# Kernel tuning notes

Measured on AMD Instinct MI355X. Metric: run time of the kernel, lower is better.

Reference implementation:

```python
"""Hybrid autoregressive decoder trunk of DEPTH layers.

Each layer:
  h = RMSNorm(x)
  one combined input projection of h -> [rnn_x | rnn_y | conv_B | conv_C | conv_x | gate_rnn | gate_conv]
  branch A (Griffin recurrent block): gelu(rnn_y) * RG-LRU(causal_conv4(rnn_x))
  branch B (short gated conv):         conv_B * causal_conv3(conv_C * conv_x)
  merge: sigmoid(gate_rnn) * A + sigmoid(gate_conv) * B, one output projection, residual add
  x = x + SwiGLU(RMSNorm(x))
  x = x + sigmoid(RMSNorm(x) @ W_pg) * (p[i] @ W_ple)      (per-layer input embedding)
Final RMSNorm.

Inputs: x (BATCH, SEQ, D_MODEL), p (DEPTH, BATCH, SEQ, PLE_DIM), per-layer weights
stacked on a leading DEPTH axis. Output: (BATCH, SEQ, D_MODEL).
"""
import jax, jax.numpy as jnp
from jax import lax
import numpy as np

D_MODEL = 1024
BATCH = 4
SEQ = 8192
DEPTH = 4

D_RNN = D_MODEL
RG_HEADS = 4
RG_BLOCK = D_RNN // RG_HEADS
RG_C = 8.0
CONV4_WIDTH = 4
D_CONV = D_MODEL
CONV3_WIDTH = 3
D_FF = ((8 * D_MODEL + 3 * 256 - 1) // (3 * 256)) * 256
PLE_DIM = 256
EPS = 1e-6
IN_SPLITS = (D_RNN, D_RNN, D_CONV, D_CONV, D_CONV, D_MODEL, D_MODEL)
W_IN = sum(IN_SPLITS)
IN_OFFSETS = tuple(int(v) for v in np.cumsum(IN_SPLITS)[:-1])


def rmsnorm(x, g):
    xf = x.astype(jnp.float32)
    y = xf * lax.rsqrt(jnp.mean(xf * xf, axis=-1, keepdims=True) + EPS)
    return (y * g.astype(jnp.float32)).astype(x.dtype)


def causal_depthwise_conv(x, w):
    k_w = w.shape[0]
    t = x.shape[1]
    xp = jnp.pad(x, ((0, 0), (k_w - 1, 0), (0, 0)))
    y = xp[:, 0:t] * w[0]
    for k in range(1, k_w):
        y = y + xp[:, k:k + t] * w[k]
    return y


def block_diag_linear(x, w, b):
    bsz, t, _ = x.shape
    xh = x.reshape(bsz, t, RG_HEADS, RG_BLOCK)
    y = jnp.einsum("bthi,hij->bthj", xh, w) + b
    return y.reshape(bsz, t, RG_HEADS * RG_BLOCK)


def rg_lru(x, w_r, b_r, w_i, b_i, lam):
    r = jax.nn.sigmoid(block_diag_linear(x, w_r, b_r).astype(jnp.float32))
    i = jax.nn.sigmoid(block_diag_linear(x, w_i, b_i).astype(jnp.float32))
    log_a = -RG_C * r * jax.nn.softplus(-lam.astype(jnp.float32))
    a = jnp.exp(log_a)
    mult = jnp.sqrt(-jnp.expm1(2.0 * log_a))
    u = mult * (i * x.astype(jnp.float32))

    def step(h, au):
        a_t, u_t = au
        h = a_t * h + u_t
        return h, h

    h0 = jnp.zeros((x.shape[0], x.shape[2]), jnp.float32)
    _, hs = lax.scan(step, h0, (jnp.swapaxes(a, 0, 1), jnp.swapaxes(u, 0, 1)))
    return jnp.swapaxes(hs, 0, 1).astype(x.dtype)


def hybrid_layer(x, p_i, g_mix, w_in, conv4_w, conv4_b, w_rg_r, b_rg_r, w_rg_i, b_rg_i,
                 lru_lambda, conv3_w, w_out, g_ffn, w_gate_up, w_down, g_ple, w_ple_gate, w_ple):
    h = rmsnorm(x, g_mix)
    z = h @ w_in
    rnn_x, rnn_y, conv_b, conv_c, conv_x, gate_rnn, gate_conv = jnp.split(z, IN_OFFSETS, axis=-1)
    rnn_x = causal_depthwise_conv(rnn_x, conv4_w) + conv4_b
    y_rnn = jax.nn.gelu(rnn_y) * rg_lru(rnn_x, w_rg_r, b_rg_r, w_rg_i, b_rg_i, lru_lambda)
    y_conv = conv_b * causal_depthwise_conv(conv_c * conv_x, conv3_w)
    merged = jax.nn.sigmoid(gate_rnn) * y_rnn + jax.nn.sigmoid(gate_conv) * y_conv
    x = x + merged @ w_out
    h = rmsnorm(x, g_ffn)
    g, u = jnp.split(h @ w_gate_up, 2, axis=-1)
    x = x + (jax.nn.silu(g) * u) @ w_down
    gate = jax.nn.sigmoid(rmsnorm(x, g_ple) @ w_ple_gate)
    x = x + gate * (p_i @ w_ple)
    return x


def setup_inputs(seed: int = 0) -> dict:
    key = jax.random.key(seed)
    ks = jax.random.split(key, 20)

    def nrm(k, shape, fan_in):
        return jax.random.normal(k, shape, jnp.float32) * (fan_in ** -0.5)

    def gain(k, shape):
        return 1.0 + 0.05 * jax.random.normal(k, shape, jnp.float32)

    def bias(k, shape):
        return 0.02 * jax.random.normal(k, shape, jnp.float32)

    x = jax.random.normal(ks[0], (BATCH, SEQ, D_MODEL), jnp.float32)
    p = jax.random.normal(ks[1], (DEPTH, BATCH, SEQ, PLE_DIM), jnp.float32)
    g_mix = gain(ks[2], (DEPTH, D_MODEL))
    w_in = nrm(ks[3], (DEPTH, D_MODEL, W_IN), D_MODEL)
    conv4_w = nrm(ks[4], (DEPTH, CONV4_WIDTH, D_RNN), CONV4_WIDTH)
    conv4_b = bias(ks[5], (DEPTH, D_RNN))
    w_rg_r = nrm(ks[6], (DEPTH, RG_HEADS, RG_BLOCK, RG_BLOCK), RG_BLOCK)
    b_rg_r = bias(ks[7], (DEPTH, RG_HEADS, RG_BLOCK))
    w_rg_i = nrm(ks[8], (DEPTH, RG_HEADS, RG_BLOCK, RG_BLOCK), RG_BLOCK)
    b_rg_i = bias(ks[9], (DEPTH, RG_HEADS, RG_BLOCK))
    a_c = jax.random.uniform(ks[10], (DEPTH, D_RNN), jnp.float32, minval=0.9, maxval=0.999)
    a0 = a_c ** (1.0 / RG_C)
    lru_lambda = jnp.log(a0) - jnp.log1p(-a0)
    conv3_w = nrm(ks[11], (DEPTH, CONV3_WIDTH, D_CONV), CONV3_WIDTH)
    w_out = nrm(ks[12], (DEPTH, D_MODEL, D_MODEL), D_MODEL)
    g_ffn = gain(ks[13], (DEPTH, D_MODEL))
    w_gate_up = nrm(ks[14], (DEPTH, D_MODEL, 2 * D_FF), D_MODEL)
    w_down = nrm(ks[15], (DEPTH, D_FF, D_MODEL), D_FF)
    g_ple = gain(ks[16], (DEPTH, D_MODEL))
    w_ple_gate = nrm(ks[17], (DEPTH, D_MODEL, D_MODEL), D_MODEL)
    w_ple = nrm(ks[18], (DEPTH, PLE_DIM, D_MODEL), PLE_DIM)
    g_final = gain(ks[19], (D_MODEL,))
    return {"x": x, "p": p, "g_mix": g_mix, "w_in": w_in, "conv4_w": conv4_w,
            "conv4_b": conv4_b, "w_rg_r": w_rg_r, "b_rg_r": b_rg_r, "w_rg_i": w_rg_i,
            "b_rg_i": b_rg_i, "lru_lambda": lru_lambda, "conv3_w": conv3_w, "w_out": w_out,
            "g_ffn": g_ffn, "w_gate_up": w_gate_up, "w_down": w_down, "g_ple": g_ple,
            "w_ple_gate": w_ple_gate, "w_ple": w_ple, "g_final": g_final}


def reference(x, p, g_mix, w_in, conv4_w, conv4_b, w_rg_r, b_rg_r, w_rg_i, b_rg_i,
              lru_lambda, conv3_w, w_out, g_ffn, w_gate_up, w_down, g_ple, w_ple_gate,
              w_ple, g_final):
    for i in range(DEPTH):
        x = hybrid_layer(x, p[i], g_mix[i], w_in[i], conv4_w[i], conv4_b[i], w_rg_r[i],
                         b_rg_r[i], w_rg_i[i], b_rg_i[i], lru_lambda[i], conv3_w[i], w_out[i],
                         g_ffn[i], w_gate_up[i], w_down[i], g_ple[i], w_ple_gate[i], w_ple[i])
    return rmsnorm(x, g_final)
```

## Files before the change

### kernel.hip

```cpp
#include <hip/hip_runtime.h>
#include <hip/hip_cooperative_groups.h>
#include <cstdio>
#include <cstdint>
namespace cg = cooperative_groups;

#define LAS __attribute__((address_space(3)))
typedef unsigned short bf16_t;
typedef short bf16x8 __attribute__((ext_vector_type(8)));
typedef float f32x4 __attribute__((ext_vector_type(4)));
typedef float f32x2 __attribute__((ext_vector_type(2)));
typedef unsigned u32x4 __attribute__((ext_vector_type(4)));
typedef unsigned u32x2 __attribute__((ext_vector_type(2)));

constexpr int DM = 1024, BATCH = 4, SEQ = 8192, DEPTH = 4, M = BATCH * SEQ;
constexpr int DFF = 2816, WIN = 7168, PLE = 256;
constexpr int LCH = 64, NCHUNK = M / LCH;
constexpr float EPS = 1e-6f;

constexpr size_t MiB = 1u << 20;
constexpr size_t WS_SSQ1 = 0 * MiB, WS_SSQ2 = 2 * MiB, WS_SSQ3 = 4 * MiB, WS_PS = 6 * MiB, WS_HS = 8 * MiB, WS_CARRY = 10 * MiB, WS_SP8 = 12 * MiB;
constexpr size_t WS_BAR = 13 * MiB, BAR_BYTES = 16384;
constexpr size_t WS_WIN = 16 * MiB;
constexpr size_t WS_WG = 30 * MiB;
constexpr size_t WS_WOUT = 32 * MiB;
constexpr size_t WS_WGU = 34 * MiB;
constexpr size_t WS_WDN = 45 * MiB;
constexpr size_t WS_WPG = 51 * MiB;
constexpr size_t WS_WPLE = 53 * MiB;
constexpr size_t WS_PB = 56 * MiB;
constexpr size_t WS_XB = 72 * MiB;
constexpr size_t WS_RX = 136 * MiB;
constexpr size_t WS_CX = 200 * MiB;
constexpr size_t WS_GY = 264 * MiB;
constexpr size_t WS_GB = 328 * MiB;
constexpr size_t WS_XC = 392 * MiB;
constexpr size_t WS_U = 456 * MiB;
constexpr size_t WS_ACT = 136 * MiB;
constexpr size_t WS_END = 520 * MiB;
static_assert(WS_GY == WS_CX + 64 * MiB && WS_GB == WS_GY + 64 * MiB, "CX | GY | GB consecutive");

constexpr int NSUB = 9;
constexpr int RING_BYTES = 131072;
constexpr int SSQ_TAB_OFF = RING_BYTES + 1024;
constexpr int LDS_BYTES = SSQ_TAB_OFF + 16384 + 1024;

__device__ __forceinline__ unsigned cvt_pk_bf16(float lo, float hi) { unsigned r; asm volatile("v_cvt_pk_bf16_f32 %0, %1, %2" : "=v"(r) : "v"(lo), "v"(hi)); return r; }
__device__ __forceinline__ u32x4 pack8(const float (&f)[8]) { u32x4 w; w.x = cvt_pk_bf16(f[0], f[1]); w.y = cvt_pk_bf16(f[2], f[3]); w.z = cvt_pk_bf16(f[4], f[5]); w.w = cvt_pk_bf16(f[6], f[7]); return w; }
__device__ __forceinline__ void unpack8(const u32x4 w, float (&f)[8]) {
    f[0] = __uint_as_float(w.x << 16); f[1] = __uint_as_float(w.x & 0xffff0000u); f[2] = __uint_as_float(w.y << 16); f[3] = __uint_as_float(w.y & 0xffff0000u);
    f[4] = __uint_as_float(w.z << 16); f[5] = __uint_as_float(w.z & 0xffff0000u); f[6] = __uint_as_float(w.w << 16); f[7] = __uint_as_float(w.w & 0xffff0000u); }
__device__ __forceinline__ void unpack4(const u32x2 w, float (&f)[4]) {
    f[0] = __uint_as_float(w.x << 16); f[1] = __uint_as_float(w.x & 0xffff0000u); f[2] = __uint_as_float(w.y << 16); f[3] = __uint_as_float(w.y & 0xffff0000u); }
__device__ __forceinline__ float sigm(float v) { return __builtin_amdgcn_rcpf(1.f + __expf(-v)); }
__device__ __forceinline__ float gelu_tanh(float v) { return v * sigm(1.5957691216057308f * (v + 0.044715f * v * v * v)); }
__device__ __forceinline__ float row_rstd(const float* ssq, int row) {
    const f32x4* p = (const f32x4*)(ssq + (size_t)row * 16);
    const f32x4 a = p[0], b = p[1], c = p[2], d = p[3];
    const float s = (((a.x + a.y) + (a.z + a.w)) + ((b.x + b.y) + (b.z + b.w))) + (((c.x + c.y) + (c.z + c.w)) + ((d.x + d.y) + (d.z + d.w)));
    return rsqrtf(s * (1.0f / DM) + EPS);
}
__device__ __forceinline__ float row_rstd_q(const float* ssq, int row, int fq) {
    const f32x4 a = *(const f32x4*)(ssq + (size_t)row * 16 + fq * 4);
    float s = (a.x + a.y) + (a.z + a.w); s += __shfl_xor(s, 16); s += __shfl_xor(s, 32);
    return rsqrtf(s * (1.0f / DM) + EPS);
}
__device__ __forceinline__ f32x4 exp2n4(f32x4 x) {
    const f32x4 a = x * (-1.4426950408889634f); f32x4 e; e.x = __builtin_amdgcn_exp2f(a.x); e.y = __builtin_amdgcn_exp2f(a.y); e.z = __builtin_amdgcn_exp2f(a.z); e.w = __builtin_amdgcn_exp2f(a.w); return e; }
__device__ __forceinline__ f32x4 rcp4(f32x4 d) { f32x4 r; r.x = __builtin_amdgcn_rcpf(d.x); r.y = __builtin_amdgcn_rcpf(d.y); r.z = __builtin_amdgcn_rcpf(d.z); r.w = __builtin_amdgcn_rcpf(d.w); return r; }
__device__ __forceinline__ f32x4 sigm4(f32x4 x) { return rcp4(exp2n4(x) + 1.0f); }
__device__ __forceinline__ u32x2 pack4(f32x4 v) { u32x2 w; w.x = cvt_pk_bf16(v.x, v.y); w.y = cvt_pk_bf16(v.z, v.w); return w; }
__device__ __forceinline__ f32x4 unpack4v(const u32x2 w) { return (f32x4){__uint_as_float(w.x << 16), __uint_as_float(w.x & 0xffff0000u), __uint_as_float(w.y << 16), __uint_as_float(w.y & 0xffff0000u)}; }
__device__ __forceinline__ float row_rstd_lds(const LAS float* tab, int rl, int fq) {
    const f32x4 a = *(const LAS f32x4*)(tab + rl * 16 + fq * 4);
    float s = (a.x + a.y) + (a.z + a.w); s += __shfl_xor(s, 16); s += __shfl_xor(s, 32);
    return rsqrtf(s * (1.0f / DM) + EPS);
}
#define EPI_FENCE() asm volatile("" ::: "memory")
#define LDS_WAIT() asm volatile("s_waitcnt lgkmcnt(0)" ::: "memory")

namespace pg8 {
constexpr int BM = 256, BK = 64, HALF = 128, HTB = HALF * BK * 2, NXCD = 8, WGM = 8;
__host__ __device__ __forceinline__ int lds_byte(int r, int c) { const int st = (r >> 4) * 2 + (c >> 5), rr = r & 15, cc = c & 31, ob = rr * 64 + cc * 2; return st * 1024 + (ob ^ (((ob >> 9) & 1) << 5)); }
__host__ __device__ __forceinline__ void stage_rc(int b, int& R, int& C) { const int st = b / 1024, sb = b % 1024, swz = sb ^ (((sb >> 9) & 1) << 5); R = (st >> 1) * 16 + swz / 64; C = (st & 1) * 32 + (swz % 64) / 2; }
__host__ __device__ __forceinline__ int perm32(int rho) { const int n = rho >> 4, i = rho & 15; return 8 * (i >> 2) + 4 * n + (i & 3); }

struct Unit { int pm, pn; };
struct Gemm { const bf16_t* A; const bf16_t* Bt; };

struct StaticOrder {
    int nM, nN, nwg, G, c;
    __device__ void init(int M_, int N_, int G_, int c_) { nM = M_ / BM; nN = N_ / BM; nwg = nM * nN; G = G_; c = c_; }
    __device__ bool next(int i, Unit& u) const {
        const long L = (long)i * G + c; if (L >= nwg) return false;
        int wgid = (int)L; { const int q = nwg / NXCD, r = nwg % NXCD, xcd = wgid % NXCD, off = wgid / NXCD; wgid = (xcd < r ? xcd * (q + 1) : r * (q + 1) + (xcd - r) * q) + off; }
        const int nig = WGM * nN, gid = wgid / nig, fm = gid * WGM, gsz = (nM - fm) < WGM ? (nM - fm) : WGM;
        u.pm = fm + ((wgid % nig) % gsz); u.pn = (wgid % nig) / gsz; return true;
    }
};

typedef f32x4 Acc[2][2][4][2];

struct EpiWin {
    static constexpr bool PREF = true;
    bf16_t* RX; bf16_t* CX; const float* ssq; const LAS float* tab;
    __device__ __forceinline__ void operator()(const Acc& acc, const Unit& u, int wr, int wc, int fr, int fq) const {
        const int row0 = u.pm * BM + wr * 64 + fr;
        float rsv[2][4];
#pragma unroll
        for (int ai = 0; ai < 2; ++ai)
#pragma unroll
            for (int m = 0; m < 4; ++m) rsv[ai][m] = row_rstd_lds(tab, wr * 64 + fr + ai * HALF + m * 16, fq);
        EPI_FENCE();
        if (u.pn < 4) {
#pragma unroll
            for (int ai = 0; ai < 2; ++ai)
#pragma unroll
                for (int m = 0; m < 4; ++m) { const int row = row0 + ai * HALF + m * 16; const float rs = rsv[ai][m];
                    bf16_t* rp = RX + (size_t)row * DM + u.pn * BM + wc * 32 + 8 * fq;
#pragma unroll
                    for (int bj = 0; bj < 2; ++bj) { const u32x2 p0 = pack4(acc[ai][bj][m][0] * rs), p1 = pack4(acc[ai][bj][m][1] * rs);
                        *(u32x4*)(rp + bj * HALF) = (u32x4){p0.x, p0.y, p1.x, p1.y}; } EPI_FENCE(); }
        } else {
            const int q = (u.pn - 4) >> 3, j = (u.pn - 4) & 7;
            bf16_t* dst = CX + (size_t)q * (size_t)(32u << 20) + j * 128 + wc * 32 + 8 * fq;
#pragma unroll
            for (int ai = 0; ai < 2; ++ai)
#pragma unroll
                for (int m = 0; m < 4; ++m) { const int row = row0 + ai * HALF + m * 16; const float rs = rsv[ai][m];
                    u32x4 w;
#pragma unroll
                    for (int n = 0; n < 2; ++n) { const f32x4 v0 = acc[ai][0][m][n] * rs, v1 = acc[ai][1][m][n] * rs; f32x4 o;
                        if (q == 0) o = v0 * v1;
                        else if (q == 1) { const f32x4 t = (v0 * v0 * 0.044715f + 1.0f) * v0 * 1.5957691216057308f;
                            o = v0 * rcp4((exp2n4(t) + 1.0f) * (exp2n4(v1) + 1.0f)); }
                        else o = v0 * sigm4(v1);
                        const u32x2 p = pack4(o); if (n == 0) { w.x = p.x; w.y = p.y; } else { w.z = p.x; w.w = p.y; } }
                    *(u32x4*)(dst + (size_t)row * DM) = w; EPI_FENCE(); }
        }
    }
};
struct EpiGate {
    static constexpr bool PREF = false;
    bf16_t* PR; bf16_t* PI; const float* br; const float* bi;
    __device__ __forceinline__ void operator()(const Acc& acc, const Unit& u, int wr, int wc, int fr, int fq) const {
        const int row0 = u.pm * BM + wr * 64 + fr;
        const int c0 = (u.pn >> 1) * 256 + (u.pn & 1) * 128 + wc * 32 + 8 * fq;
        const f32x4 br0 = *(const f32x4*)(br + c0), br1 = *(const f32x4*)(br + c0 + 4), bi0 = *(const f32x4*)(bi + c0), bi1 = *(const f32x4*)(bi + c0 + 4);
#pragma unroll
        for (int ai = 0; ai < 2; ++ai)
#pragma unroll
            for (int m = 0; m < 4; ++m) { const int row = row0 + ai * HALF + m * 16; const unsigned off = (unsigned)row * DM + c0;
                const u32x2 r0 = pack4(acc[ai][0][m][0] + br0), r1 = pack4(acc[ai][0][m][1] + br1), i0 = pack4(acc[ai][1][m][0] + bi0), i1 = pack4(acc[ai][1][m][1] + bi1);
                *(u32x4*)(PR + off) = (u32x4){r0.x, r0.y, r1.x, r1.y}; *(u32x4*)(PI + off) = (u32x4){i0.x, i0.y, i1.x, i1.y}; EPI_FENCE(); }
    }
};
struct EpiRes {
    static constexpr bool PREF = false;
    const bf16_t* xin; bf16_t* xout; float* ssq;
    __device__ __forceinline__ void operator()(const Acc& acc, const Unit& u, int wr, int wc, int fr, int fq) const {
        const int row0 = u.pm * BM + wr * 64 + fr; const int col0 = u.pn * BM + wc * 32 + 8 * fq;
#pragma unroll
        for (int ai = 0; ai < 2; ++ai) {
            u32x4 xw[4][2];
#pragma unroll
            for (int m = 0; m < 4; ++m)
#pragma unroll
                for (int bj = 0; bj < 2; ++bj) xw[m][bj] = *(const u32x4*)(xin + (unsigned)(row0 + ai * HALF + m * 16) * DM + col0 + bj * HALF);
            EPI_FENCE();
#pragma unroll
            for (int m = 0; m < 4; ++m) { const int row = row0 + ai * HALF + m * 16; float ss = 0.f;
#pragma unroll
                for (int bj = 0; bj < 2; ++bj) { const unsigned off = (unsigned)row * DM + col0 + bj * HALF;
                    const f32x4 v0 = unpack4v((u32x2){xw[m][bj].x, xw[m][bj].y}) + acc[ai][bj][m][0], v1 = unpack4v((u32x2){xw[m][bj].z, xw[m][bj].w}) + acc[ai][bj][m][1];
                    const f32x4 q = v0 * v0 + v1 * v1; ss += (q.x + q.y) + (q.z + q.w);
                    const u32x2 p0 = pack4(v0), p1 = pack4(v1); *(u32x4*)(xout + off) = (u32x4){p0.x, p0.y, p1.x, p1.y}; }
                ss += __shfl_xor(ss, 16); ss += __shfl_xor(ss, 32);
                if (fq == 0) ssq[(size_t)row * 16 + u.pn * 4 + wc] = ss; }
            EPI_FENCE();
        }
    }
};
struct EpiPle {
    static constexpr bool PREF = true;
    const bf16_t* xin; bf16_t* xout; const bf16_t* E; const float* ssq; float* ssq_out; const LAS float* tab;
    __device__ __forceinline__ void operator()(const Acc& acc, const Unit& u, int wr, int wc, int fr, int fq) const {
        const int row0 = u.pm * BM + wr * 64 + fr; const int col0 = u.pn * BM + wc * 32 + 8 * fq;
        float rsv[2][4];
#pragma unroll
        for (int ai = 0; ai < 2; ++ai)
#pragma unroll
            for (int m = 0; m < 4; ++m) rsv[ai][m] = row_rstd_lds(tab, wr * 64 + fr + ai * HALF + m * 16, fq);
        EPI_FENCE();
#pragma unroll
        for (int ai = 0; ai < 2; ++ai)
#pragma unroll
            for (int mh = 0; mh < 4; mh += 2) {
                u32x4 xw[2][2], ew[2][2];
#pragma unroll
                for (int m = 0; m < 2; ++m)
#pragma unroll
                    for (int bj = 0; bj < 2; ++bj) { const unsigned off = (unsigned)(row0 + ai * HALF + (mh + m) * 16) * DM + col0 + bj * HALF; xw[m][bj] = *(const u32x4*)(xin + off); ew[m][bj] = *(const u32x4*)(E + off); }
                EPI_FENCE();
#pragma unroll
                for (int m = 0; m < 2; ++m) { const int row = row0 + ai * HALF + (mh + m) * 16; const float rs = rsv[ai][mh + m]; float ss = 0.f;
#pragma unroll
                    for (int bj = 0; bj < 2; ++bj) { const unsigned off = (unsigned)row * DM + col0 + bj * HALF;
                        const f32x4 v0 = unpack4v((u32x2){xw[m][bj].x, xw[m][bj].y}) + sigm4(acc[ai][bj][mh + m][0] * rs) * unpack4v((u32x2){ew[m][bj].x, ew[m][bj].y});
                        const f32x4 v1 = unpack4v((u32x2){xw[m][bj].z, xw[m][bj].w}) + sigm4(acc[ai][bj][mh + m][1] * rs) * unpack4v((u32x2){ew[m][bj].z, ew[m][bj].w});
                        const f32x4 q = v0 * v0 + v1 * v1; ss += (q.x + q.y) + (q.z + q.w);
                        const u32x2 p0 = pack4(v0), p1 = pack4(v1); *(u32x4*)(xout + off) = (u32x4){p0.x, p0.y, p1.x, p1.y}; }
                    ss += __shfl_xor(ss, 16); ss += __shfl_xor(ss, 32);
                    if (fq == 0) ssq_out[(size_t)row * 16 + u.pn * 4 + wc] = ss; }
                EPI_FENCE();
            }
    }
};
struct EpiSwi {
    static constexpr bool PREF = true;
    bf16_t* ACT; const float* ssq; const LAS float* tab;
    __device__ __forceinline__ void operator()(const Acc& acc, const Unit& u, int wr, int wc, int fr, int fq) const {
        const int row0 = u.pm * BM + wr * 64 + fr; const int col0 = u.pn * 128 + wc * 32 + 8 * fq;
        float rsv[2][4];
#pragma unroll
        for (int ai = 0; ai < 2; ++ai)
#pragma unroll
            for (int m = 0; m < 4; ++m) rsv[ai][m] = row_rstd_lds(tab, wr * 64 + fr + ai * HALF + m * 16, fq);
        EPI_FENCE();
#pragma unroll
        for (int ai = 0; ai < 2; ++ai)
#pragma unroll
            for (int m = 0; m < 4; ++m) { const int row = row0 + ai * HALF + m * 16; const float rs = rsv[ai][m];
                const f32x4 g0 = acc[ai][0][m][0] * rs, g1 = acc[ai][0][m][1] * rs;
                const u32x2 p0 = pack4(g0 * sigm4(g0) * (acc[ai][1][m][0] * rs)), p1 = pack4(g1 * sigm4(g1) * (acc[ai][1][m][1] * rs));
                *(u32x4*)(ACT + (size_t)row * DFF + col0) = (u32x4){p0.x, p0.y, p1.x, p1.y}; EPI_FENCE(); }
    }
};
// ... 235 lines not shown
__device__ __forceinline__ void conv_late(const Ctx& c, int l) {
    LAS float* scr = (LAS float*)(c.lds + c.wave * 16384);
    bf16_t* WOUT = (bf16_t*)(c.ws + WS_WOUT); bf16_t* WGU = (bf16_t*)(c.ws + WS_WGU); bf16_t* WDN = (bf16_t*)(c.ws + WS_WDN); bf16_t* WPG = (bf16_t*)(c.ws + WS_WPG); bf16_t* WPLE = (bf16_t*)(c.ws + WS_WPLE);
    const float* w_out = c.in[12] + (size_t)l * DM * DM; const float* g_ffn = c.in[13] + l * DM; const float* w_gu = c.in[14] + (size_t)l * DM * 2 * DFF;
    const float* w_dn = c.in[15] + (size_t)l * DFF * DM; const float* g_ple = c.in[16] + l * DM; const float* w_pg = c.in[17] + (size_t)l * DM * DM; const float* w_ple = c.in[18] + (size_t)l * PLE * DM;
    constexpr int I_O = 16 * 32, I_GU = 16 * 176, I_DN = 44 * 32, I_PG = 16 * 32, I_PL = 4 * 32;
    for (int it = c.gw; it < I_O + I_GU + I_DN + I_PG + I_PL; it += c.NGW) {
        int r = it;
        if (r < I_O) { const int kb = r / 32, nb = r % 32, k0 = 64 * kb, n0 = 32 * nb; wconv_item(w_out + (size_t)k0 * DM + n0, DM, nullptr, WOUT + (size_t)n0 * DM + k0, DM, scr, c.lane); continue; } r -= I_O;
        if (r < I_GU) { const int kb = r / 176, nb = r % 176, k0 = 64 * kb, n0 = 32 * nb; const int pn = n0 >> 8, half = (n0 >> 7) & 1, off = n0 & 127;
            wconv_item(w_gu + (size_t)k0 * (2 * DFF) + half * DFF + 128 * pn + off, 2 * DFF, g_ffn + k0, WGU + (size_t)n0 * DM + k0, DM, scr, c.lane); continue; } r -= I_GU;
        if (r < I_DN) { const int kb = r / 32, nb = r % 32, k0 = 64 * kb, n0 = 32 * nb; wconv_item(w_dn + (size_t)k0 * DM + n0, DM, nullptr, WDN + (size_t)n0 * DFF + k0, DFF, scr, c.lane); continue; } r -= I_DN;
        if (r < I_PG) { const int kb = r / 32, nb = r % 32, k0 = 64 * kb, n0 = 32 * nb; wconv_item(w_pg + (size_t)k0 * DM + n0, DM, g_ple + k0, WPG + (size_t)n0 * DM + k0, DM, scr, c.lane); continue; } r -= I_PG;
        { const int kb = r / 32, nb = r % 32, k0 = 64 * kb, n0 = 32 * nb; wconv_item(w_ple + (size_t)k0 * DM + n0, DM, nullptr, WPLE + (size_t)n0 * PLE + k0, PLE, scr, c.lane); }
    }
    const float* p = c.in[1] + (size_t)l * M * PLE; bf16_t* PB = (bf16_t*)(c.ws + WS_PB);
    for (int it0 = c.gtid; it0 < M * PLE / 8; it0 += 4 * c.NT) {
        f32x4 a[4], b[4];
#pragma unroll
        for (int q = 0; q < 4; ++q) { const int it = it0 + q * c.NT; if (it < M * PLE / 8) { a[q] = *(const f32x4*)(p + (size_t)it * 8); b[q] = *(const f32x4*)(p + (size_t)it * 8 + 4); } }
#pragma unroll
        for (int q = 0; q < 4; ++q) { const int it = it0 + q * c.NT; if (it < M * PLE / 8) {
            u32x4 w; w.x = cvt_pk_bf16(a[q].x, a[q].y); w.y = cvt_pk_bf16(a[q].z, a[q].w); w.z = cvt_pk_bf16(b[q].x, b[q].y); w.w = cvt_pk_bf16(b[q].z, b[q].w); *(u32x4*)(PB + (size_t)it * 8) = w; } }
    }
}

__device__ __forceinline__ float wave_sum(float v) {
#pragma unroll
    for (int o = 1; o < 64; o <<= 1) v += __shfl_xor(v, o);
    return v;
}

__device__ __forceinline__ void prologue(const Ctx& c) {
    const float* x = c.in[0]; bf16_t* XB = (bf16_t*)c.X; float* ssq1 = (float*)(c.ws + WS_SSQ1);
    for (int m0 = c.gw * 4; m0 < M; m0 += c.NGW * 4) {
        f32x4 v[4][4];
#pragma unroll
        for (int r = 0; r < 4; ++r) { const f32x4* xr = (const f32x4*)(x + (size_t)(m0 + r) * DM) + c.lane;
#pragma unroll
            for (int j = 0; j < 4; ++j) v[r][j] = xr[64 * j]; }
#pragma unroll
        for (int r = 0; r < 4; ++r) { const int m = m0 + r; float s = 0.f;
#pragma unroll
            for (int j = 0; j < 4; ++j) s += (v[r][j].x * v[r][j].x + v[r][j].y * v[r][j].y) + (v[r][j].z * v[r][j].z + v[r][j].w * v[r][j].w);
            s = wave_sum(s);
            u32x2* o = (u32x2*)(XB + (size_t)m * DM) + c.lane;
#pragma unroll
            for (int j = 0; j < 4; ++j) { u32x2 w; w.x = cvt_pk_bf16(v[r][j].x, v[r][j].y); w.y = cvt_pk_bf16(v[r][j].z, v[r][j].w); o[64 * j] = w; }
            if (c.lane < 16) ssq1[(size_t)m * 16 + c.lane] = (c.lane == 0) ? s : 0.f; }
    }
    float* sp8 = (float*)(c.ws + WS_SP8); const float* lam = c.in[10];
    for (int i = c.gtid; i < DEPTH * DM; i += c.NT) sp8[i] = 8.0f * log1pf(expf(-lam[i]));
    conv_early(c, 0);
}

__device__ __forceinline__ void conv4_phase(const Ctx& c, int l) {
    const bf16_t* RX = (const bf16_t*)(c.ws + WS_RX); bf16_t* XC = (bf16_t*)(c.ws + WS_XC);
    const float* w4 = c.in[4] + (size_t)l * 4 * DM; const float* b4 = c.in[5] + l * DM;
    for (int item = c.gtid; item < (M / 8) * 128; item += c.NT) {
        const int run = item >> 7, c0 = (item & 127) * 8, t0 = run * 8;
        float w[4][8], b[8];
#pragma unroll
        for (int k = 0; k < 4; ++k) { const f32x4 a = *(const f32x4*)(w4 + k * DM + c0), bb = *(const f32x4*)(w4 + k * DM + c0 + 4);
            w[k][0] = a.x; w[k][1] = a.y; w[k][2] = a.z; w[k][3] = a.w; w[k][4] = bb.x; w[k][5] = bb.y; w[k][6] = bb.z; w[k][7] = bb.w; }
        { const f32x4 a = *(const f32x4*)(b4 + c0), bb = *(const f32x4*)(b4 + c0 + 4); b[0] = a.x; b[1] = a.y; b[2] = a.z; b[3] = a.w; b[4] = bb.x; b[5] = bb.y; b[6] = bb.z; b[7] = bb.w; }
        float h0[8], h1[8], h2[8];
        if ((t0 & (SEQ - 1)) == 0) {
#pragma unroll
            for (int e = 0; e < 8; ++e) { h0[e] = 0.f; h1[e] = 0.f; h2[e] = 0.f; }
        } else {
            unpack8(*(const u32x4*)(RX + (size_t)(t0 - 3) * DM + c0), h0); unpack8(*(const u32x4*)(RX + (size_t)(t0 - 2) * DM + c0), h1); unpack8(*(const u32x4*)(RX + (size_t)(t0 - 1) * DM + c0), h2);
        }
        u32x4 wrow[8];
#pragma unroll
        for (int i = 0; i < 8; ++i) wrow[i] = *(const u32x4*)(RX + (size_t)(t0 + i) * DM + c0);
#pragma unroll
        for (int i = 0; i < 8; ++i) { float f[8], o[8]; unpack8(wrow[i], f);
#pragma unroll
            for (int e = 0; e < 8; ++e) { o[e] = b[e] + w[0][e] * h0[e] + w[1][e] * h1[e] + w[2][e] * h2[e] + w[3][e] * f[e]; h0[e] = h1[e]; h1[e] = h2[e]; h2[e] = f[e]; }
            *(u32x4*)(XC + (size_t)(t0 + i) * DM + c0) = pack8(o); }
    }
}

__device__ __forceinline__ f32x4 gate_em4(f32x4 x2) {
    f32x4 em = x2 * (x2 * (x2 * (x2 * (x2 * (x2 * 0.0013888889f + 0.0083333338f) + 0.041666668f) + 0.16666667f) + 0.5f) + 1.0f);
    if (__builtin_amdgcn_ballot_w64((x2.x <= -0.25f) | (x2.y <= -0.25f) | (x2.z <= -0.25f) | (x2.w <= -0.25f)) != 0ull) {
#pragma unroll
        for (int e = 0; e < 4; ++e) if (x2[e] <= -0.25f) em[e] = __expf(x2[e]) - 1.f; }
    return em;
}
__device__ __forceinline__ void gate_step4(f32x4 pr, f32x4 pi, f32x4 xc, f32x4 sp, f32x4& hl, f32x4& cp) {
    const f32x4 r = sigm4(pr), ig = sigm4(pi);
    const f32x4 lg = -(r * sp), em = gate_em4(lg + lg);
    f32x4 s; s.x = __builtin_amdgcn_sqrtf(-em.x); s.y = __builtin_amdgcn_sqrtf(-em.y); s.z = __builtin_amdgcn_sqrtf(-em.z); s.w = __builtin_amdgcn_sqrtf(-em.w);
    const f32x4 a = exp2n4(-lg);
    hl = a * hl + s * ig * xc; cp = cp * a;
}
__device__ __forceinline__ void scan_local(const Ctx& c, int l) {
    bf16_t* PR = (bf16_t*)(c.ws + WS_RX); bf16_t* PI = (bf16_t*)(c.ws + WS_U); const bf16_t* XC = (const bf16_t*)(c.ws + WS_XC);
    float* PS = (float*)(c.ws + WS_PS); float* HS = (float*)(c.ws + WS_HS); const float* sp8 = (const float*)(c.ws + WS_SP8) + l * DM;
    if (c.tid >= 256) return;
    for (int item = (c.gtid >> 9) * 256 + c.tid; item < NCHUNK * 128; item += c.G * 256) {
        const int chunk = item >> 7, c0 = (item & 127) * 8;
        const f32x4 sp0 = *(const f32x4*)(sp8 + c0), sp1 = *(const f32x4*)(sp8 + c0 + 4);
        f32x4 hl0 = (f32x4){0.f, 0.f, 0.f, 0.f}, hl1 = hl0, cp0 = (f32x4){1.f, 1.f, 1.f, 1.f}, cp1 = cp0;
        const size_t base = (size_t)chunk * LCH * DM + c0;
        u32x4 nr_[4], ni_[4], nx_[4];
#pragma unroll
        for (int j = 0; j < 4; ++j) { const size_t o = base + (size_t)j * DM; nr_[j] = *(const u32x4*)(PR + o); ni_[j] = *(const u32x4*)(PI + o); nx_[j] = *(const u32x4*)(XC + o); }
#pragma unroll 1
        for (int tb = 0; tb < LCH; tb += 4) {
            u32x4 wr_[4], wi_[4], wx_[4];
#pragma unroll
            for (int j = 0; j < 4; ++j) { wr_[j] = nr_[j]; wi_[j] = ni_[j]; wx_[j] = nx_[j]; }
            if (tb + 4 < LCH) {
#pragma unroll
                for (int j = 0; j < 4; ++j) { const size_t o = base + (size_t)(tb + 4 + j) * DM; nr_[j] = *(const u32x4*)(PR + o); ni_[j] = *(const u32x4*)(PI + o); nx_[j] = *(const u32x4*)(XC + o); } }
#pragma unroll
            for (int j = 0; j < 4; ++j) {
                gate_step4(unpack4v((u32x2){wr_[j].x, wr_[j].y}), unpack4v((u32x2){wi_[j].x, wi_[j].y}), unpack4v((u32x2){wx_[j].x, wx_[j].y}), sp0, hl0, cp0);
                gate_step4(unpack4v((u32x2){wr_[j].z, wr_[j].w}), unpack4v((u32x2){wi_[j].z, wi_[j].w}), unpack4v((u32x2){wx_[j].z, wx_[j].w}), sp1, hl1, cp1);
                const size_t o = base + (size_t)(tb + j) * DM;
                const u32x2 h0 = pack4(hl0), h1 = pack4(hl1), q0 = pack4(cp0), q1 = pack4(cp1);
                *(u32x4*)(PI + o) = (u32x4){h0.x, h0.y, h1.x, h1.y}; *(u32x4*)(PR + o) = (u32x4){q0.x, q0.y, q1.x, q1.y}; }
        }
        *(f32x4*)(PS + (size_t)chunk * DM + c0) = cp0; *(f32x4*)(PS + (size_t)chunk * DM + c0 + 4) = cp1;
        *(f32x4*)(HS + (size_t)chunk * DM + c0) = hl0; *(f32x4*)(HS + (size_t)chunk * DM + c0 + 4) = hl1;
    }
}
__device__ __forceinline__ void merge_phase(const Ctx& c, int l, unsigned bx) {
    const bf16_t* CP = (const bf16_t*)(c.ws + WS_RX); const bf16_t* HL = (const bf16_t*)(c.ws + WS_U); const bf16_t* CX = (const bf16_t*)(c.ws + WS_CX);
    const bf16_t* GY = (const bf16_t*)(c.ws + WS_GY); const bf16_t* GB = (const bf16_t*)(c.ws + WS_GB); bf16_t* MG = (bf16_t*)(c.ws + WS_XC);
    const float* PS = (const float*)(c.ws + WS_PS); const float* HS = (const float*)(c.ws + WS_HS); const float* w3 = c.in[11] + (size_t)l * 3 * DM;
    LAS float* carr = (LAS float*)c.lds;
    constexpr int CPS = SEQ / LCH;
    for (int rb = (int)bx; rb < M / 128; rb += c.G) {
        const int k0 = 2 * rb, kk0 = k0 % CPS, kbase = k0 - kk0;
        { const int c2 = 2 * c.tid; f32x2 carry = (f32x2){0.f, 0.f};
#pragma unroll 1
          for (int k = 0; k < kk0; k += 16) {
              f32x2 P[16], H[16];
#pragma unroll
              for (int j = 0; j < 16; ++j) { const int kc = (k + j < kk0) ? (k + j) : (kk0 - 1); P[j] = *(const f32x2*)(PS + (size_t)(kbase + kc) * DM + c2); H[j] = *(const f32x2*)(HS + (size_t)(kbase + kc) * DM + c2); }
#pragma unroll
              for (int j = 0; j < 16; ++j) { if (k + j < kk0) carry = P[j] * carry + H[j]; } }
          const f32x2 P = *(const f32x2*)(PS + (size_t)k0 * DM + c2), H = *(const f32x2*)(HS + (size_t)k0 * DM + c2);
          const f32x2 carry1 = P * carry + H;
          carr[c2] = carry.x; carr[c2 + 1] = carry.y; carr[DM + c2] = carry1.x; carr[DM + c2 + 1] = carry1.y; }
        __syncthreads();
#pragma unroll 1
        for (int it = 0; it < 4; ++it) {
            const int item = c.tid + 512 * it, run = item >> 7, c0 = (item & 127) * 8, t0 = rb * 128 + run * 8;
            float w[3][8], cr[8];
#pragma unroll
            for (int k = 0; k < 3; ++k) { const f32x4 a = *(const f32x4*)(w3 + k * DM + c0), bb = *(const f32x4*)(w3 + k * DM + c0 + 4);
                w[k][0] = a.x; w[k][1] = a.y; w[k][2] = a.z; w[k][3] = a.w; w[k][4] = bb.x; w[k][5] = bb.y; w[k][6] = bb.z; w[k][7] = bb.w; }
            { const LAS f32x4* cp4 = (const LAS f32x4*)(carr + (run >> 3) * DM + c0); const f32x4 a = cp4[0], bb = cp4[1]; cr[0] = a.x; cr[1] = a.y; cr[2] = a.z; cr[3] = a.w; cr[4] = bb.x; cr[5] = bb.y; cr[6] = bb.z; cr[7] = bb.w; }
            float p0[8], p1[8];
            if ((t0 & (SEQ - 1)) == 0) {
#pragma unroll
                for (int e = 0; e < 8; ++e) { p0[e] = 0.f; p1[e] = 0.f; }
            } else { unpack8(*(const u32x4*)(CX + (size_t)(t0 - 2) * DM + c0), p0); unpack8(*(const u32x4*)(CX + (size_t)(t0 - 1) * DM + c0), p1); }
#pragma unroll
            for (int ib = 0; ib < 8; ib += 4) {
                u32x4 whl[4], wcp[4], wgy[4], wgb[4], wcx[4];
#pragma unroll
                for (int i = 0; i < 4; ++i) { const size_t off = (size_t)(t0 + ib + i) * DM + c0;
                    whl[i] = *(const u32x4*)(HL + off); wcp[i] = *(const u32x4*)(CP + off); wgy[i] = *(const u32x4*)(GY + off); wgb[i] = *(const u32x4*)(GB + off); wcx[i] = *(const u32x4*)(CX + off); }
#pragma unroll
                for (int i = 0; i < 4; ++i) { const size_t off = (size_t)(t0 + ib + i) * DM + c0;
                    float hl[8], cp[8], gy[8], gb[8], cx[8], o[8];
                    unpack8(whl[i], hl); unpack8(wcp[i], cp); unpack8(wgy[i], gy); unpack8(wgb[i], gb); unpack8(wcx[i], cx);
#pragma unroll
                    for (int e = 0; e < 8; ++e) { const float h = hl[e] + cp[e] * cr[e]; o[e] = gy[e] * h + gb[e] * (w[0][e] * p0[e] + w[1][e] * p1[e] + w[2][e] * cx[e]); p0[e] = p1[e]; p1[e] = cx[e]; }
                    *(u32x4*)(MG + off) = pack8(o); }
            }
        }
        __syncthreads();
    }
}
__device__ __forceinline__ void final_phase(const Ctx& c) {
    const float* ssq = (const float*)(c.ws + WS_SSQ1); const float* g = c.in[19]; const bf16_t* xl = (const bf16_t*)(c.ws + WS_XC);
    f32x4 gv[4];
#pragma unroll
    for (int j = 0; j < 4; ++j) gv[j] = ((const f32x4*)g)[c.lane + 64 * j];
    for (int m0 = c.gw * 4; m0 < M; m0 += c.NGW * 4) {
        u32x2 xw[4][4]; float rs[4];
#pragma unroll
        for (int r = 0; r < 4; ++r) { const u32x2* xr = (const u32x2*)(xl + (size_t)(m0 + r) * DM) + c.lane; rs[r] = row_rstd(ssq, m0 + r);
#pragma unroll
            for (int j = 0; j < 4; ++j) xw[r][j] = xr[64 * j]; }
#pragma unroll
        for (int r = 0; r < 4; ++r) { f32x4* orow = (f32x4*)((float*)c.X + (size_t)(m0 + r) * DM) + c.lane;
#pragma unroll
            for (int j = 0; j < 4; ++j) orow[64 * j] = unpack4v(xw[r][j]) * rs[r] * gv[j]; }
    }
}

__global__ void __launch_bounds__(512, 2) fwd_mega(Args a) {
    extern __shared__ __attribute__((aligned(16))) unsigned char lds_raw[];
    cg::grid_group grid = cg::this_grid();
    volatile LAS unsigned* bst = (volatile LAS unsigned*)((LAS unsigned char*)lds_raw + RING_BYTES + 256);
    if (threadIdx.x < 8) bst[threadIdx.x] = 0u;
    __syncthreads();
    const XcdBarrier xbar = xcd_barrier_post((unsigned*)(a.ws + WS_BAR), bst);
    unsigned* xcnt = (unsigned*)(a.ws + WS_BAR) + 3584;
    if (threadIdx.x == 0) bst[4] = xb_add(&xcnt[64 * xbar.x], 1u);
    __syncthreads();
    const unsigned my_rank = (unsigned)__builtin_amdgcn_readfirstlane((int)bst[4]);
    unsigned vcu = blockIdx.x; bool vcu_known = false;
#ifndef KREP_WIN
#define KREP_WIN 1
#endif
#ifndef DUPMASK
#define DUPMASK 0
#endif
#ifndef EXTRA_SYNCS
#define EXTRA_SYNCS 0
#endif
    bool dup_done = false;
    for (int ph = a.ph_lo; ph < a.ph_hi; ++ph) {
        if (!vcu_known && ph > a.ph_lo) {
            bool ok = (gridDim.x % 8u) == 0u;
            for (unsigned j = 0; j < 8; ++j) ok = ok && ((unsigned)__builtin_amdgcn_readfirstlane((int)xb_ld(&xcnt[64 * j])) == gridDim.x / 8u);
            if (ok && xbar.x < 8u && my_rank < gridDim.x / 8u) vcu = my_rank * 8u + xbar.x;
            vcu_known = true;
        }
        int tid_ = threadIdx.x; unsigned bx_ = vcu; size_t zoff_ = 0;
        asm volatile("" : "+v"(tid_)); asm volatile("" : "+s"(bx_)); asm volatile("" : "+s"(zoff_));
        unsigned char* ws = a.ws + zoff_; float* outp = a.out + zoff_;
        Ctx c;
        c.in = a.in; c.ws = ws; c.X = outp; c.lds = (LAS unsigned char*)lds_raw;
        c.tid = tid_; c.lane = c.tid & 63; c.wave = __builtin_amdgcn_readfirstlane(c.tid >> 6);
        c.G = gridDim.x; c.gtid = bx_ * 512 + c.tid; c.NT = c.G * 512; c.gw = bx_ * 8 + c.wave; c.NGW = c.G * 8;
        bf16_t* XB = (bf16_t*)(ws + WS_XB);
        bf16_t* XBA = (bf16_t*)outp;
        float* ssq1 = (float*)(ws + WS_SSQ1); float* ssq2 = (float*)(ws + WS_SSQ2); float* ssq3 = (float*)(ws + WS_SSQ3);
        if (ph == 0) prologue(c);
        else if (ph == 1 + NSUB * DEPTH) final_phase(c);
        else {
            const int l = (ph - 1) / NSUB, s = (ph - 1) % NSUB;
            pg8::StaticOrder S;
            switch (s) {
#if !defined(ONLY) || ONLY == 0
            case 0: {
                pg8::Gemm g{XBA, (const bf16_t*)(ws + WS_WIN)}; S.init(M, WIN, c.G, bx_);
                pg8::EpiWin E{(bf16_t*)(ws + WS_RX), (bf16_t*)(ws + WS_CX), ssq1, (const LAS float*)(c.lds + SSQ_TAB_OFF)};
                pg8::gemm_phase<DM, DM, DM, 0, KREP_WIN>(c.lds, c.tid, g, S, E); } break;
#endif
#if !defined(ONLY) || ONLY == 1
            case 1: conv4_phase(c, l); conv_late(c, l); break;
#endif
#if !defined(ONLY) || ONLY == 2
            case 2: {
                pg8::Gemm g{(const bf16_t*)(ws + WS_XC), (const bf16_t*)(ws + WS_WG)}; S.init(M, 2048, c.G, bx_);
                pg8::EpiGate E{(bf16_t*)(ws + WS_RX), (bf16_t*)(ws + WS_U), a.in[7] + l * DM, a.in[9] + l * DM};
                pg8::gemm_phase<256, DM, 256, 256>(c.lds, c.tid, g, S, E); } break;
#endif
#if !defined(ONLY) || ONLY == 3
            case 3: scan_local(c, l); if (l + 1 < DEPTH) conv_early(c, l + 1); break;
#endif
#if !defined(ONLY) || ONLY == 5
            case 4: merge_phase(c, l, bx_); break;
#endif
#if !defined(ONLY) || ONLY == 6
            case 5: {
                { pg8::Gemm g{(const bf16_t*)(ws + WS_XC), (const bf16_t*)(ws + WS_WOUT)}; S.init(M, DM, c.G, bx_);
                  pg8::EpiRes E{XBA, XB, ssq2};
                  pg8::gemm_phase<DM, DM, DM, 0>(c.lds, c.tid, g, S, E); }
                { int tid2 = c.tid; asm volatile("" : "+v"(tid2));
                  pg8::Gemm g{(const bf16_t*)(ws + WS_PB), (const bf16_t*)(ws + WS_WPLE)}; S.init(M, DM, c.G, bx_);
                  pg8::EpiBf E{(bf16_t*)(ws + WS_U), DM};
                  pg8::gemm_phase<PLE, PLE, PLE, 0>(c.lds, tid2, g, S, E); } } break;
#endif
#if !defined(ONLY) || ONLY == 7
            case 6: {
                pg8::Gemm g{XB, (const bf16_t*)(ws + WS_WGU)}; S.init(M, 2 * DFF, c.G, bx_);
                pg8::EpiSwi E{(bf16_t*)(ws + WS_ACT), ssq2, (const LAS float*)(c.lds + SSQ_TAB_OFF)};
                pg8::gemm_phase<DM, DM, DM, 0>(c.lds, c.tid, g, S, E); } break;
#endif
#if !defined(ONLY) || ONLY == 8
            case 7: {
                pg8::Gemm g{(const bf16_t*)(ws + WS_ACT), (const bf16_t*)(ws + WS_WDN)}; S.init(M, DM, c.G, bx_);
                pg8::EpiRes E{XB, XB, ssq3};
                pg8::gemm_phase<DFF, DFF, DFF, 0>(c.lds, c.tid, g, S, E); } break;
#endif
#if !defined(ONLY) || ONLY == 9
            default: {
                pg8::Gemm g{XB, (const bf16_t*)(ws + WS_WPG)}; S.init(M, DM, c.G, bx_);
                pg8::EpiPle E{XB, (l == DEPTH - 1) ? (bf16_t*)(ws + WS_XC) : XBA, (const bf16_t*)(ws + WS_U), ssq3, ssq1, (const LAS float*)(c.lds + SSQ_TAB_OFF)};
                pg8::gemm_phase<DM, DM, DM, 0>(c.lds, c.tid, g, S, E); } break;
#endif
            }
        }
        if (ph + 1 < a.ph_hi) { if (a.ph_hi < 0) grid.sync(); else xcd_barrier(xbar); }
        for (int xs = 0; xs < EXTRA_SYNCS; ++xs) xcd_barrier(xbar);
        if (DUPMASK != 0 && ph >= 1 && ph <= NSUB * DEPTH && ((DUPMASK >> ((ph - 1) % NSUB)) & 1) && !dup_done) { dup_done = true; --ph; } else dup_done = false;
    }
}

extern "C" void kernel_launch(void* const* d_in, const int* in_sizes, int n_in, void* d_out, int out_size, void* d_ws, size_t ws_size, hipStream_t stream) {
    static int grid = 0;
    if (grid == 0) {
        if (n_in != 20 || out_size != M * DM || ws_size < WS_END) { fprintf(stderr, "kernel_launch: unexpected sizes n_in %d out %d ws %zu\n", n_in, out_size, ws_size); grid = -1; return; }
        int dev = 0, cus = 0, per_cu = 0;
        hipGetDevice(&dev); hipDeviceGetAttribute(&cus, hipDeviceAttributeMultiprocessorCount, dev);
        if (hipFuncSetAttribute((const void*)fwd_mega, hipFuncAttributeMaxDynamicSharedMemorySize, LDS_BYTES) != hipSuccess) { fprintf(stderr, "kernel_launch: hipFuncSetAttribute failed\n"); grid = -1; return; }
        if (hipOccupancyMaxActiveBlocksPerMultiprocessor(&per_cu, (const void*)fwd_mega, 512, LDS_BYTES) != hipSuccess || per_cu < 1) { fprintf(stderr, "kernel_launch: occupancy query gives %d\n", per_cu); per_cu = 1; }
        (void)hipGetLastError();
        grid = cus * 1;
    }
    if (grid < 0) return;
    if (hipMemsetAsync((char*)d_ws + WS_BAR, 0, BAR_BYTES, stream) != hipSuccess) { fprintf(stderr, "kernel_launch: memset failed\n"); return; }
    Args a{};
    for (int i = 0; i < 20; ++i) a.in[i] = (const float*)d_in[i];
    a.out = (float*)d_out; a.ws = (unsigned char*)d_ws; a.ph_lo = 0; a.ph_hi = 2 + NSUB * DEPTH;
    void* args[] = {&a};
    hipError_t e = hipLaunchCooperativeKernel((const void*)fwd_mega, dim3(grid), dim3(512), args, LDS_BYTES, stream);
    if (e != hipSuccess) fprintf(stderr, "cooperative launch failed: %s (grid %d)\n", hipGetErrorString(e), grid);
}
```

Measured before the change: 5.881 ms.

## Fuse RG-LRU local chunk scan into gate GEMM epilogue, drop scan phase

Moves the RG-LRU gate nonlinearities and the within-chunk linear-recurrence scan into the gate GEMM epilogue. Inside each 64-row chunk it uses DPP row shifts plus ds_bpermute to chain 16-row groups, and writes per-chunk carries PS/HS directly. This removes one grid-wide phase (NSUB 9→8), with one barrier and a full read/write pass over the PR/PI buffers, and folds conv_early into the merge phase. The standalone scan_local is rewritten with narrower 4-wide items but is no longer called. In exchange the GEMM epilogue gets heavier, with more VALU work and cross-lane ops, which may lower GEMM throughput. Chunk indexing also assumes the tile row layout lines up with LCH.

```diff
diff --git a/kernel.hip b/kernel.hip
--- a/kernel.hip
+++ b/kernel.hip
@@ -39,7 +39,7 @@
 constexpr size_t WS_END = 520 * MiB;
 static_assert(WS_GY == WS_CX + 64 * MiB && WS_GB == WS_GY + 64 * MiB, "CX | GY | GB consecutive");
 
-constexpr int NSUB = 9;
+constexpr int NSUB = 8;
 constexpr int RING_BYTES = 131072;
 constexpr int SSQ_TAB_OFF = RING_BYTES + 1024;
 constexpr int LDS_BYTES = SSQ_TAB_OFF + 16384 + 1024;
@@ -152,6 +152,57 @@
             for (int m = 0; m < 4; ++m) { const int row = row0 + ai * HALF + m * 16; const unsigned off = (unsigned)row * DM + c0;
                 const u32x2 r0 = pack4(acc[ai][0][m][0] + br0), r1 = pack4(acc[ai][0][m][1] + br1), i0 = pack4(acc[ai][1][m][0] + bi0), i1 = pack4(acc[ai][1][m][1] + bi1);
                 *(u32x4*)(PR + off) = (u32x4){r0.x, r0.y, r1.x, r1.y}; *(u32x4*)(PI + off) = (u32x4){i0.x, i0.y, i1.x, i1.y}; EPI_FENCE(); }
+    }
+};
+template <int N> __device__ __forceinline__ float dpp_row_shr(float v, float ident) {
+    return __int_as_float(__builtin_amdgcn_update_dpp(__float_as_int(ident), __float_as_int(v), 0x110 | N, 0xf, 0xf, false)); }
+template <int N> __device__ __forceinline__ void scan_step(f32x4& a, f32x4& uu) {
+#pragma unroll
+    for (int e = 0; e < 4; ++e) { const float ap = dpp_row_shr<N>(a[e], 1.0f), up = dpp_row_shr<N>(uu[e], 0.0f); uu[e] = a[e] * up + uu[e]; a[e] = a[e] * ap; } }
+struct EpiGateScan {
+    static constexpr bool PREF = false;
+    const bf16_t* XC; bf16_t* CP; bf16_t* HL; float* PS; float* HS; const float* br; const float* bi; const float* sp8;
+    __device__ __forceinline__ void operator()(const Acc& acc, const Unit& u, int wr, int wc, int fr, int fq) const {
+        const int row0 = u.pm * BM + wr * 64 + fr;
+        const int c0 = (u.pn >> 1) * 256 + (u.pn & 1) * 128 + wc * 32 + 8 * fq;
+        const int baddr = ((fq * 16) | 15) * 4;
+        f32x4 b_r[2], b_i[2], sp[2];
+#pragma unroll
+        for (int nh = 0; nh < 2; ++nh) { b_r[nh] = *(const f32x4*)(br + c0 + 4 * nh); b_i[nh] = *(const f32x4*)(bi + c0 + 4 * nh); sp[nh] = *(const f32x4*)(sp8 + c0 + 4 * nh); }
+#pragma unroll
+        for (int ai = 0; ai < 2; ++ai) {
+            u32x4 xw[4];
+#pragma unroll
+            for (int m = 0; m < 4; ++m) xw[m] = *(const u32x4*)(XC + (unsigned)(row0 + ai * HALF + m * 16) * DM + c0);
+            EPI_FENCE();
+            f32x4 Ac[2], Hc[2], cp[2], hl[2];
+#pragma unroll
+            for (int nh = 0; nh < 2; ++nh) { Ac[nh] = (f32x4){1.f, 1.f, 1.f, 1.f}; Hc[nh] = (f32x4){0.f, 0.f, 0.f, 0.f}; }
+#pragma unroll
+            for (int m = 0; m < 4; ++m) { const unsigned off = (unsigned)(row0 + ai * HALF + m * 16) * DM + c0;
+#pragma unroll
+                for (int nh = 0; nh < 2; ++nh) {
+                    const f32x4 xc = nh == 0 ? unpack4v((u32x2){xw[m].x, xw[m].y}) : unpack4v((u32x2){xw[m].z, xw[m].w});
+                    const f32x4 r = sigm4(acc[ai][0][m][nh] + b_r[nh]), ig = sigm4(acc[ai][1][m][nh] + b_i[nh]);
+                    const f32x4 lg = -(r * sp[nh]), x2 = lg + lg;
+                    f32x4 em = x2 * (x2 * (x2 * (x2 * (x2 * (x2 * 0.0013888889f + 0.0083333338f) + 0.041666668f) + 0.16666667f) + 0.5f) + 1.0f);
+                    if (__builtin_amdgcn_ballot_w64((x2.x <= -0.25f) | (x2.y <= -0.25f) | (x2.z <= -0.25f) | (x2.w <= -0.25f)) != 0ull) {
+#pragma unroll
+                        for (int e = 0; e < 4; ++e) if (x2[e] <= -0.25f) em[e] = __expf(x2[e]) - 1.f; }
+                    f32x4 s; s.x = __builtin_amdgcn_sqrtf(-em.x); s.y = __builtin_amdgcn_sqrtf(-em.y); s.z = __builtin_amdgcn_sqrtf(-em.z); s.w = __builtin_amdgcn_sqrtf(-em.w);
+                    f32x4 a = exp2n4(-lg), uu = s * ig * xc;
+                    scan_step<1>(a, uu); scan_step<2>(a, uu); scan_step<4>(a, uu); scan_step<8>(a, uu);
+                    cp[nh] = Ac[nh] * a; hl[nh] = uu + a * Hc[nh];
+                    if (m < 3) {
+#pragma unroll
+                        for (int e = 0; e < 4; ++e) { Ac[nh][e] = __int_as_float(__builtin_amdgcn_ds_bpermute(baddr, __float_as_int(cp[nh][e]))); Hc[nh][e] = __int_as_float(__builtin_amdgcn_ds_bpermute(baddr, __float_as_int(hl[nh][e]))); } }
+                }
+                const u32x2 q0 = pack4(cp[0]), q1 = pack4(cp[1]), h0 = pack4(hl[0]), h1 = pack4(hl[1]);
+                *(u32x4*)(CP + off) = (u32x4){q0.x, q0.y, q1.x, q1.y}; *(u32x4*)(HL + off) = (u32x4){h0.x, h0.y, h1.x, h1.y}; }
+            if (fr == 15) { const size_t t = (size_t)(u.pm * 4 + ai * 2 + wr) * DM + c0;
+                *(f32x4*)(PS + t) = cp[0]; *(f32x4*)(PS + t + 4) = cp[1]; *(f32x4*)(HS + t) = hl[0]; *(f32x4*)(HS + t + 4) = hl[1]; }
+            EPI_FENCE();
+        }
     }
 };
 struct EpiRes {
@@ -553,50 +604,41 @@
     }
 }
 
-__device__ __forceinline__ f32x4 gate_em4(f32x4 x2) {
-    f32x4 em = x2 * (x2 * (x2 * (x2 * (x2 * (x2 * 0.0013888889f + 0.0083333338f) + 0.041666668f) + 0.16666667f) + 0.5f) + 1.0f);
-    if (__builtin_amdgcn_ballot_w64((x2.x <= -0.25f) | (x2.y <= -0.25f) | (x2.z <= -0.25f) | (x2.w <= -0.25f)) != 0ull) {
-#pragma unroll
-        for (int e = 0; e < 4; ++e) if (x2[e] <= -0.25f) em[e] = __expf(x2[e]) - 1.f; }
-    return em;
-}
-__device__ __forceinline__ void gate_step4(f32x4 pr, f32x4 pi, f32x4 xc, f32x4 sp, f32x4& hl, f32x4& cp) {
-    const f32x4 r = sigm4(pr), ig = sigm4(pi);
-    const f32x4 lg = -(r * sp), em = gate_em4(lg + lg);
-    f32x4 s; s.x = __builtin_amdgcn_sqrtf(-em.x); s.y = __builtin_amdgcn_sqrtf(-em.y); s.z = __builtin_amdgcn_sqrtf(-em.z); s.w = __builtin_amdgcn_sqrtf(-em.w);
-    const f32x4 a = exp2n4(-lg);
-    hl = a * hl + s * ig * xc; cp = cp * a;
-}
 __device__ __forceinline__ void scan_local(const Ctx& c, int l) {
     bf16_t* PR = (bf16_t*)(c.ws + WS_RX); bf16_t* PI = (bf16_t*)(c.ws + WS_U); const bf16_t* XC = (const bf16_t*)(c.ws + WS_XC);
     float* PS = (float*)(c.ws + WS_PS); float* HS = (float*)(c.ws + WS_HS); const float* sp8 = (const float*)(c.ws + WS_SP8) + l * DM;
-    if (c.tid >= 256) return;
-    for (int item = (c.gtid >> 9) * 256 + c.tid; item < NCHUNK * 128; item += c.G * 256) {
-        const int chunk = item >> 7, c0 = (item & 127) * 8;
-        const f32x4 sp0 = *(const f32x4*)(sp8 + c0), sp1 = *(const f32x4*)(sp8 + c0 + 4);
-        f32x4 hl0 = (f32x4){0.f, 0.f, 0.f, 0.f}, hl1 = hl0, cp0 = (f32x4){1.f, 1.f, 1.f, 1.f}, cp1 = cp0;
+    for (int item = c.gtid; item < NCHUNK * 256; item += c.NT) {
+        const int chunk = item >> 8, c0 = (item & 255) * 4;
+        const f32x4 sp = *(const f32x4*)(sp8 + c0);
+        f32x4 hl = (f32x4){0.f, 0.f, 0.f, 0.f}, cp = (f32x4){1.f, 1.f, 1.f, 1.f};
         const size_t base = (size_t)chunk * LCH * DM + c0;
-        u32x4 nr_[4], ni_[4], nx_[4];
-#pragma unroll
-        for (int j = 0; j < 4; ++j) { const size_t o = base + (size_t)j * DM; nr_[j] = *(const u32x4*)(PR + o); ni_[j] = *(const u32x4*)(PI + o); nx_[j] = *(const u32x4*)(XC + o); }
+        u32x2 nr_[8], ni_[8], nx_[8];
+#pragma unroll
+        for (int j = 0; j < 8; ++j) { const size_t o = base + (size_t)j * DM; nr_[j] = *(const u32x2*)(PR + o); ni_[j] = *(const u32x2*)(PI + o); nx_[j] = *(const u32x2*)(XC + o); }
 #pragma unroll 1
-        for (int tb = 0; tb < LCH; tb += 4) {
-            u32x4 wr_[4], wi_[4], wx_[4];
-#pragma unroll
-            for (int j = 0; j < 4; ++j) { wr_[j] = nr_[j]; wi_[j] = ni_[j]; wx_[j] = nx_[j]; }
-            if (tb + 4 < LCH) {
-#pragma unroll
-                for (int j = 0; j < 4; ++j) { const size_t o = base + (size_t)(tb + 4 + j) * DM; nr_[j] = *(const u32x4*)(PR + o); ni_[j] = *(const u32x4*)(PI + o); nx_[j] = *(const u32x4*)(XC + o); } }
-#pragma unroll
-            for (int j = 0; j < 4; ++j) {
-                gate_step4(unpack4v((u32x2){wr_[j].x, wr_[j].y}), unpack4v((u32x2){wi_[j].x, wi_[j].y}), unpack4v((u32x2){wx_[j].x, wx_[j].y}), sp0, hl0, cp0);
-                gate_step4(unpack4v((u32x2){wr_[j].z, wr_[j].w}), unpack4v((u32x2){wi_[j].z, wi_[j].w}), unpack4v((u32x2){wx_[j].z, wx_[j].w}), sp1, hl1, cp1);
+        for (int tb = 0; tb < LCH; tb += 8) {
+            u32x2 wr_[8], wi_[8], wx_[8];
+#pragma unroll
+            for (int j = 0; j < 8; ++j) { wr_[j] = nr_[j]; wi_[j] = ni_[j]; wx_[j] = nx_[j]; }
+            if (tb + 8 < LCH) {
+#pragma unroll
+                for (int j = 0; j < 8; ++j) { const size_t o = base + (size_t)(tb + 8 + j) * DM; nr_[j] = *(const u32x2*)(PR + o); ni_[j] = *(const u32x2*)(PI + o); nx_[j] = *(const u32x2*)(XC + o); } }
+#pragma unroll
+            for (int j = 0; j < 8; ++j) {
+                const f32x4 pr = unpack4v(wr_[j]), pi = unpack4v(wi_[j]), xc = unpack4v(wx_[j]);
+                const f32x4 r = sigm4(pr), ig = sigm4(pi);
+                const f32x4 lg = -(r * sp), x2 = lg + lg;
+                f32x4 em = x2 * (x2 * (x2 * (x2 * (x2 * (x2 * 0.0013888889f + 0.0083333338f) + 0.041666668f) + 0.16666667f) + 0.5f) + 1.0f);
+                if (__builtin_amdgcn_ballot_w64((x2.x <= -0.25f) | (x2.y <= -0.25f) | (x2.z <= -0.25f) | (x2.w <= -0.25f)) != 0ull) {
+#pragma unroll
+                    for (int e = 0; e < 4; ++e) if (x2[e] <= -0.25f) em[e] = __expf(x2[e]) - 1.f; }
+                f32x4 s; s.x = __builtin_amdgcn_sqrtf(-em.x); s.y = __builtin_amdgcn_sqrtf(-em.y); s.z = __builtin_amdgcn_sqrtf(-em.z); s.w = __builtin_amdgcn_sqrtf(-em.w);
+                const f32x4 a = exp2n4(-lg), uu = s * ig * xc;
+                hl = a * hl + uu; cp = cp * a;
                 const size_t o = base + (size_t)(tb + j) * DM;
-                const u32x2 h0 = pack4(hl0), h1 = pack4(hl1), q0 = pack4(cp0), q1 = pack4(cp1);
-                *(u32x4*)(PI + o) = (u32x4){h0.x, h0.y, h1.x, h1.y}; *(u32x4*)(PR + o) = (u32x4){q0.x, q0.y, q1.x, q1.y}; }
-        }
-        *(f32x4*)(PS + (size_t)chunk * DM + c0) = cp0; *(f32x4*)(PS + (size_t)chunk * DM + c0 + 4) = cp1;
-        *(f32x4*)(HS + (size_t)chunk * DM + c0) = hl0; *(f32x4*)(HS + (size_t)chunk * DM + c0 + 4) = hl1;
+                *(u32x2*)(PI + o) = pack4(hl); *(u32x2*)(PR + o) = pack4(cp); }
+        }
+        *(f32x4*)(PS + (size_t)chunk * DM + c0) = cp; *(f32x4*)(HS + (size_t)chunk * DM + c0) = hl;
     }
 }
 __device__ __forceinline__ void merge_phase(const Ctx& c, int l, unsigned bx) {
@@ -725,17 +767,14 @@
 #if !defined(ONLY) || ONLY == 2
             case 2: {
                 pg8::Gemm g{(const bf16_t*)(ws + WS_XC), (const bf16_t*)(ws + WS_WG)}; S.init(M, 2048, c.G, bx_);
-                pg8::EpiGate E{(bf16_t*)(ws + WS_RX), (bf16_t*)(ws + WS_U), a.in[7] + l * DM, a.in[9] + l * DM};
+                pg8::EpiGateScan E{(const bf16_t*)(ws + WS_XC), (bf16_t*)(ws + WS_RX), (bf16_t*)(ws + WS_U), (float*)(ws + WS_PS), (float*)(ws + WS_HS), a.in[7] + l * DM, a.in[9] + l * DM, (const float*)(ws + WS_SP8) + l * DM};
                 pg8::gemm_phase<256, DM, 256, 256>(c.lds, c.tid, g, S, E); } break;
 #endif
-#if !defined(ONLY) || ONLY == 3
-            case 3: scan_local(c, l); if (l + 1 < DEPTH) conv_early(c, l + 1); break;
-#endif
 #if !defined(ONLY) || ONLY == 5
-            case 4: merge_phase(c, l, bx_); break;
+            case 3: merge_phase(c, l, bx_); if (l + 1 < DEPTH) conv_early(c, l + 1); break;
 #endif
 #if !defined(ONLY) || ONLY == 6
-            case 5: {
+            case 4: {
                 { pg8::Gemm g{(const bf16_t*)(ws + WS_XC), (const bf16_t*)(ws + WS_WOUT)}; S.init(M, DM, c.G, bx_);
                   pg8::EpiRes E{XBA, XB, ssq2};
                   pg8::gemm_phase<DM, DM, DM, 0>(c.lds, c.tid, g, S, E); }
@@ -745,13 +784,13 @@
                   pg8::gemm_phase<PLE, PLE, PLE, 0>(c.lds, tid2, g, S, E); } } break;
 #endif
 #if !defined(ONLY) || ONLY == 7
-            case 6: {
+            case 5: {
                 pg8::Gemm g{XB, (const bf16_t*)(ws + WS_WGU)}; S.init(M, 2 * DFF, c.G, bx_);
                 pg8::EpiSwi E{(bf16_t*)(ws + WS_ACT), ssq2, (const LAS float*)(c.lds + SSQ_TAB_OFF)};
                 pg8::gemm_phase<DM, DM, DM, 0>(c.lds, c.tid, g, S, E); } break;
 #endif
 #if !defined(ONLY) || ONLY == 8
-            case 7: {
+            case 6: {
                 pg8::Gemm g{(const bf16_t*)(ws + WS_ACT), (const bf16_t*)(ws + WS_WDN)}; S.init(M, DM, c.G, bx_);
                 pg8::EpiRes E{XB, XB, ssq3};
                 pg8::gemm_phase<DFF, DFF, DFF, 0>(c.lds, c.tid, g, S, E); } break;
```

After: 5.798 ms. About the same (-1.4%).
